# Kernel optimization log

Measured on AMD Instinct MI355X. Metric: run time of the kernel, lower is better.

The kernel has to match this reference:

```python
import math
import jax, jax.numpy as jnp
from jax import lax

D_MODEL = 1024
BATCH = 8
SEQ = 8192
DEPTH = 2

D_FF = 2816
N_EVEN = (DEPTH + 1) // 2
N_ODD = DEPTH // 2
S5_WIDTH = D_MODEL // 2
S5_GROUP = 16
S5_GROUPS = S5_WIDTH // S5_GROUP
S5_STATE = 64
GLA_HEADS = 4
GLA_DK = D_MODEL // 4 // GLA_HEADS
GLA_DV = D_MODEL // 2 // GLA_HEADS
GLA_RANK = 16
GLA_GATE_NORM = 16.0
RET_HEADS = 8
RET_DK = D_MODEL // RET_HEADS
RET_DV = 2 * D_MODEL // RET_HEADS
ROPE_BASE = 10000.0
CHUNK = 64
EPS = 1e-6

AB_IN = S5_WIDTH + 2 * GLA_HEADS * GLA_DK + 2 * GLA_HEADS * GLA_DV + 2 * GLA_RANK
AB_OUT = S5_WIDTH + GLA_HEADS * GLA_DV
RET_IN = 2 * RET_HEADS * RET_DK + 2 * RET_HEADS * RET_DV
RET_OUT = RET_HEADS * RET_DV


def rmsnorm(x, g):
    xf = x.astype(jnp.float32)
    y = xf * lax.rsqrt(jnp.mean(xf * xf, axis=-1, keepdims=True) + EPS)
    return (y * g.astype(jnp.float32)).astype(x.dtype)


def head_rmsnorm(o, g):
    y = o * lax.rsqrt(jnp.mean(o * o, axis=-1, keepdims=True) + EPS)
    return y * g.astype(jnp.float32).reshape(o.shape[-2], o.shape[-1])


def swiglu_ffn(h, w1, w2):
    gate, up = jnp.split(h @ w1, 2, axis=-1)
    return (jax.nn.silu(gate) * up) @ w2


def to_heads(t, n_heads):
    b, l, _ = t.shape
    return t.reshape(b, l, n_heads, -1).transpose(0, 2, 1, 3)


def flip_seq(t):
    return jnp.flip(t, axis=2)


def _complex_affine_combine(e1, e2):
    a1r, a1i, b1r, b1i = e1
    a2r, a2i, b2r, b2i = e2
    return (a2r * a1r - a2i * a1i,
            a2r * a1i + a2i * a1r,
            a2r * b1r - a2i * b1i + b2r,
            a2r * b1i + a2i * b1r + b2i)


def s5_bidirectional(u, lam_re, lam_im, b_re, b_im, c_re, c_im, log_dt, d_skip):
    f32 = jnp.float32
    uf = u.astype(f32)
    seq_len = u.shape[1]
    y = uf * d_skip.astype(f32).reshape(S5_GROUPS, S5_GROUP)
    for direction in range(2):
        lr = jnp.minimum(lam_re[direction].astype(f32), -1e-4)
        li = lam_im[direction].astype(f32)
        dt = jnp.exp(log_dt[direction].astype(f32))[:, None]
        mag = jnp.exp(lr * dt)
        ar = mag * jnp.cos(li * dt)
        ai = mag * jnp.sin(li * dt)
        den = lr * lr + li * li
        cr = ((ar - 1.0) * lr + ai * li) / den
        ci = (ai * lr - (ar - 1.0) * li) / den
        br = b_re[direction].astype(f32)
        bi = b_im[direction].astype(f32)
        bbr = cr[..., None] * br - ci[..., None] * bi
        bbi = cr[..., None] * bi + ci[..., None] * br
        bu_r = jnp.einsum('blgp,gnp->blgn', uf, bbr)
        bu_i = jnp.einsum('blgp,gnp->blgn', uf, bbi)
        a_r = jnp.broadcast_to(ar[None, None], (1, seq_len) + ar.shape)
        a_i = jnp.broadcast_to(ai[None, None], (1, seq_len) + ai.shape)
        _, _, xr, xi = lax.associative_scan(_complex_affine_combine, (a_r, a_i, bu_r, bu_i),
                                            reverse=(direction == 1), axis=1)
        y = y + jnp.einsum('blgn,gpn->blgp', xr, c_re[direction].astype(f32)) \
              - jnp.einsum('blgn,gpn->blgp', xi, c_im[direction].astype(f32))
    return y


def gla_chunked(q, k, v, g, strict):
    b_, h_, l_, dk = q.shape
    dv = v.shape[-1]
    n = l_ // CHUNK
    q = q.reshape(b_, h_, n, CHUNK, dk)
    k = k.reshape(b_, h_, n, CHUNK, dk)
    v = v.reshape(b_, h_, n, CHUNK, dv)
    g = g.reshape(b_, h_, n, CHUNK, dk)
    cum = jnp.cumsum(g, axis=3)
    q_dec = q * jnp.exp(cum)
    k_inv = k * jnp.exp(-cum)
    mask = jnp.tril(jnp.ones((CHUNK, CHUNK), dtype=bool), k=-1 if strict else 0)
    scores = jnp.where(mask, jnp.einsum('bhnid,bhnjd->bhnij', q_dec, k_inv), 0.0)
    o_intra = jnp.einsum('bhnij,bhnjv->bhniv', scores, v)
    last = cum[:, :, :, -1:, :]
    kv = jnp.einsum('bhnjd,bhnjv->bhndv', k * jnp.exp(last - cum), v)
    chunk_decay = jnp.exp(last[:, :, :, 0, :])

    def step(state, inp):
        dec, kv_c = inp
        return dec[..., None] * state + kv_c, state

    _, s_before = lax.scan(step, jnp.zeros((b_, h_, dk, dv), jnp.float32),
                           (jnp.moveaxis(chunk_decay, 2, 0), jnp.moveaxis(kv, 2, 0)))
    s_before = jnp.moveaxis(s_before, 0, 2)
    o_inter = jnp.einsum('bhnid,bhndv->bhniv', q_dec, s_before)
    return (o_intra + o_inter).reshape(b_, h_, l_, dv)


def retention_chunkwise(q, k, v, log_gamma, strict):
    b_, h_, l_, dk = q.shape
    dv = v.shape[-1]
    n = l_ // CHUNK
    q = q.reshape(b_, h_, n, CHUNK, dk)
    k = k.reshape(b_, h_, n, CHUNK, dk)
    v = v.reshape(b_, h_, n, CHUNK, dv)
    idx_i = jnp.arange(CHUNK)
    diff_i = idx_i[:, None] - idx_i[None, :]
    mask = diff_i >= (1 if strict else 0)
    idx = idx_i.astype(jnp.float32)
    diff = jnp.maximum(diff_i, 0).astype(jnp.float32)
    decay_mat = jnp.where(mask[None], jnp.exp(diff[None] * log_gamma[:, None, None]), 0.0)
    scores = jnp.einsum('bhnid,bhnjd->bhnij', q, k) * decay_mat[None, :, None]
    o_intra = jnp.einsum('bhnij,bhnjv->bhniv', scores, v)
    zeta = jnp.exp((CHUNK - 1.0 - idx)[None, :] * log_gamma[:, None])
    xi = jnp.exp((idx + 1.0)[None, :] * log_gamma[:, None])
    kv = jnp.einsum('bhnjd,bhnjv,hj->bhndv', k, v, zeta)
    chunk_decay = jnp.exp(CHUNK * log_gamma)

    def step(state, kv_c):
        return chunk_decay[None, :, None, None] * state + kv_c, state

    _, r_before = lax.scan(step, jnp.zeros((b_, h_, dk, dv), jnp.float32), jnp.moveaxis(kv, 2, 0))
    r_before = jnp.moveaxis(r_before, 0, 2)
    o_inter = jnp.einsum('bhnid,bhndv,hi->bhniv', q, r_before, xi)
    return (o_intra + o_inter).reshape(b_, h_, l_, dv)


def rotary(t):
    dk = t.shape[-1]
    half = dk // 2
    pos = jnp.arange(t.shape[2], dtype=jnp.float32)
    inv = jnp.exp(-math.log(ROPE_BASE) * jnp.arange(half, dtype=jnp.float32) / half)
    ang = pos[:, None] * inv[None, :]
    cos, sin = jnp.cos(ang), jnp.sin(ang)
    t1, t2 = t[..., :half], t[..., half:]
    return jnp.concatenate([t1 * cos - t2 * sin, t1 * sin + t2 * cos], axis=-1)


def s5_gla_mixer(h, w_in, lam_re, lam_im, b_re, b_im, c_re, c_im, log_dt, d_skip, w_glu,
                 w_gk, b_gk, gla_norm, w_out):
    b_, l_, _ = h.shape
    hk = GLA_HEADS * GLA_DK
    hv = GLA_HEADS * GLA_DV
    proj = h @ w_in
    cuts = [S5_WIDTH, S5_WIDTH + hk, S5_WIDTH + 2 * hk, S5_WIDTH + 2 * hk + hv, S5_WIDTH + 2 * hk + 2 * hv]
    u, q, k, v, og, glo = jnp.split(proj, cuts, axis=-1)
    y = s5_bidirectional(u.reshape(b_, l_, S5_GROUPS, S5_GROUP), lam_re, lam_im, b_re, b_im,
                         c_re, c_im, log_dt, d_skip).reshape(b_, l_, S5_WIDTH)
    gy = jax.nn.gelu(y).astype(h.dtype)
    s5_out = gy * jax.nn.sigmoid(gy @ w_glu)
    glo = glo.reshape(b_, l_, 2, GLA_RANK)
    gk = jnp.einsum('blsr,srk->blsk', glo, w_gk) + b_gk
    gk = jax.nn.log_sigmoid(gk.astype(jnp.float32)) / GLA_GATE_NORM
    qh = to_heads(q, GLA_HEADS).astype(jnp.float32) * GLA_DK ** -0.5
    kh = to_heads(k, GLA_HEADS).astype(jnp.float32)
    vh = to_heads(v, GLA_HEADS).astype(jnp.float32)
    gf = to_heads(gk[:, :, 0], GLA_HEADS)
    gb = to_heads(gk[:, :, 1], GLA_HEADS)
    o_f = gla_chunked(qh, kh, vh, gf, strict=False)
    o_b = flip_seq(gla_chunked(flip_seq(qh), flip_seq(kh), flip_seq(vh), flip_seq(gb), strict=True))
    o = head_rmsnorm((o_f + o_b).transpose(0, 2, 1, 3), gla_norm).reshape(b_, l_, hv)
    gla_out = o.astype(h.dtype) * jax.nn.silu(og)
    return jnp.concatenate([s5_out, gla_out], axis=-1) @ w_out


def retention_mixer(h, w_in, ret_norm, w_out):
    b_, l_, _ = h.shape
    hk = RET_HEADS * RET_DK
    hv = RET_HEADS * RET_DV
    q, k, v, og = jnp.split(h @ w_in, [hk, 2 * hk, 2 * hk + hv], axis=-1)
    qh = rotary(to_heads(q, RET_HEADS).astype(jnp.float32))
    kh = rotary(to_heads(k, RET_HEADS).astype(jnp.float32)) * RET_DK ** -0.5
    vh = to_heads(v, RET_HEADS).astype(jnp.float32)
    lg_f = jnp.log1p(-jnp.exp2(-5.0 - jnp.arange(RET_HEADS, dtype=jnp.float32)))
    lg_b = lg_f[::-1]
    o_f = retention_chunkwise(qh, kh, vh, lg_f, strict=False)
    o_b = flip_seq(retention_chunkwise(flip_seq(qh), flip_seq(kh), flip_seq(vh), lg_b, strict=True))
    o = head_rmsnorm((o_f + o_b).transpose(0, 2, 1, 3), ret_norm).reshape(b_, l_, hv)
    return (o.astype(h.dtype) * jax.nn.silu(og)) @ w_out


def setup_inputs(seed: int = 0) -> dict:
    key = jax.random.key(seed)
    ks = jax.random.split(key, 32)
    f32 = jnp.float32

    def nrm(k, shape, scale):
        return jax.random.normal(k, shape, f32) * scale

    def gain(k, shape):
        return 1.0 + 0.02 * jax.random.normal(k, shape, f32)

    n_idx = jnp.arange(S5_STATE, dtype=f32)
    return {
        'x': nrm(ks[0], (BATCH, SEQ, D_MODEL), 1.0),
        'ffn1_norm': gain(ks[1], (DEPTH, D_MODEL)),
        'ffn1_w1': nrm(ks[2], (DEPTH, D_MODEL, 2 * D_FF), D_MODEL ** -0.5),
        'ffn1_w2': nrm(ks[3], (DEPTH, D_FF, D_MODEL), D_FF ** -0.5),
        'mix_norm': gain(ks[4], (DEPTH, D_MODEL)),
        'ffn2_norm': gain(ks[5], (DEPTH, D_MODEL)),
        'ffn2_w1': nrm(ks[6], (DEPTH, D_MODEL, 2 * D_FF), D_MODEL ** -0.5),
        'ffn2_w2': nrm(ks[7], (DEPTH, D_FF, D_MODEL), D_FF ** -0.5),
        'ab_w_in': nrm(ks[8], (N_EVEN, D_MODEL, AB_IN), D_MODEL ** -0.5),
        's5_lambda_re': -0.5 + 0.01 * jax.random.normal(ks[9], (N_EVEN, 2, S5_GROUPS, S5_STATE), f32),
        's5_lambda_im': math.pi * n_idx + 0.01 * jax.random.normal(ks[10], (N_EVEN, 2, S5_GROUPS, S5_STATE), f32),
        's5_b_re': nrm(ks[11], (N_EVEN, 2, S5_GROUPS, S5_STATE, S5_GROUP), (2 * S5_GROUP) ** -0.5),
        's5_b_im': nrm(ks[12], (N_EVEN, 2, S5_GROUPS, S5_STATE, S5_GROUP), (2 * S5_GROUP) ** -0.5),
        's5_c_re': nrm(ks[13], (N_EVEN, 2, S5_GROUPS, S5_GROUP, S5_STATE), (2 * S5_STATE) ** -0.5),
        's5_c_im': nrm(ks[14], (N_EVEN, 2, S5_GROUPS, S5_GROUP, S5_STATE), (2 * S5_STATE) ** -0.5),
        's5_log_dt': jax.random.uniform(ks[15], (N_EVEN, 2, S5_GROUPS), f32, math.log(1e-3), math.log(1e-1)),
        's5_d': nrm(ks[16], (N_EVEN, S5_WIDTH), 1.0),
        's5_w_glu': nrm(ks[17], (N_EVEN, S5_WIDTH, S5_WIDTH), S5_WIDTH ** -0.5),
        'gla_w_gk': nrm(ks[18], (N_EVEN, 2, GLA_RANK, GLA_HEADS * GLA_DK), GLA_RANK ** -0.5),
        'gla_b_gk': nrm(ks[19], (N_EVEN, 2, GLA_HEADS * GLA_DK), 0.1),
        'gla_norm': gain(ks[20], (N_EVEN, GLA_HEADS * GLA_DV)),
        'ab_w_out': nrm(ks[21], (N_EVEN, AB_OUT, D_MODEL), AB_OUT ** -0.5),
        'ret_w_in': nrm(ks[22], (N_ODD, D_MODEL, RET_IN), D_MODEL ** -0.5),
        'ret_norm': gain(ks[23], (N_ODD, RET_OUT)),
# ... rest of the reference not shown
```

## Files before the change

kernel.hip:

```cpp
#include <hip/hip_runtime.h>
#include <hip/hip_cooperative_groups.h>
#include <cstdio>
#include <cstdint>
namespace cg = cooperative_groups;

#ifndef ONE_LAUNCH
#define ONE_LAUNCH 1
#endif

#ifndef PHASE_MASK
#define PHASE_MASK 0xffffffffffull
#endif
#define EN(n) (((PHASE_MASK) >> (n)) & 1ull)
#ifndef PROBE_MASK
#define PROBE_MASK 0ull
#endif
#define LAS __attribute__((address_space(3)))
typedef unsigned short bf16_t;
typedef short bf16x8 __attribute__((ext_vector_type(8)));
typedef float f32x4 __attribute__((ext_vector_type(4)));
typedef float f32x2 __attribute__((ext_vector_type(2)));
typedef unsigned u32x2 __attribute__((ext_vector_type(2)));
typedef unsigned u32x4 __attribute__((ext_vector_type(4)));
__device__ __forceinline__ u32x4 mk4(unsigned a, unsigned b, unsigned c, unsigned d) { return (u32x4){a, b, c, d}; }
// ... 553 lines not shown
#pragma unroll
        for (int ks = 0; ks < 2; ++ks) { const bf16x8 af = frag_tr(kA + ks * 32 * 136 + wid * 16, 136, lane);
#pragma unroll
            for (int nt = 0; nt < 8; ++nt) { const bf16x8 bfr = frag_tr(Vs + ks * 32 * 136 + nt * 16, 136, lane); acc[nt] = __builtin_amdgcn_mfma_f32_16x16x32_bf16(bfr, af, acc[nt], 0, 0, 0); } }
        const int row = wid * 16 + (lane & 15), dir = row >> 6, d = row & 63; bf16_t* out = GST + ((size_t)(((b * 4 + h) * 2 + dir) * 128 + c)) * 8192 + d * 128 + 4 * (lane >> 4);
#pragma unroll
        for (int nt = 0; nt < 8; ++nt) { uint2 w; w.x = pack2(acc[nt][0], acc[nt][1]); w.y = pack2(acc[nt][2], acc[nt][3]); *(uint2*)(out + nt * 16) = w; } }
    lds_barrier();
}

__device__ void phase_gla_b(CP P) {
    bf16_t* GST = (bf16_t*)(P->ws + OFF_GST); const float* GDEC = (const float*)(P->ws + OFF_GDEC);
    for (int idx = obid() * NTHR + otid(); idx < 64 * 1024; idx += gridDim.x * NTHR) {
        const int bhd = idx >> 10, e = (idx & 1023) * 8, d = e >> 7, dir = bhd & 1;
        f32x4 S0 = (f32x4){0.f, 0.f, 0.f, 0.f}, S1 = S0;
        bf16_t* base = GST + ((size_t)bhd * 128) * 8192 + e; const float* dbase = GDEC + ((size_t)bhd * 128) * 64 + d;
#pragma unroll 1
        for (int c0 = 0; c0 < 128; c0 += 8) { uint4 t[8]; float dc[8];
#pragma unroll
            for (int k = 0; k < 8; ++k) { const int c = dir == 0 ? c0 + k : 127 - (c0 + k); t[k] = *(const uint4*)(base + (size_t)c * 8192); dc[k] = dbase[(size_t)c * 64]; }
#pragma unroll
            for (int k = 0; k < 8; ++k) { const int c = dir == 0 ? c0 + k : 127 - (c0 + k);
                uint4 o; o.x = pack2(S0[0], S0[1]); o.y = pack2(S0[2], S0[3]); o.z = pack2(S1[0], S1[1]); o.w = pack2(S1[2], S1[3]); *(uint4*)(base + (size_t)c * 8192) = o;
                S0 = dc[k] * S0 + (f32x4){bflo(t[k].x), bfhi(t[k].x), bflo(t[k].y), bfhi(t[k].y)}; S1 = dc[k] * S1 + (f32x4){bflo(t[k].z), bfhi(t[k].z), bflo(t[k].w), bfhi(t[k].w)}; } }
    }
}

__device__ void gla_c_unit(CP P, int unit, LAS unsigned char* lds) {
    const int c = unit & 127, h = (unit >> 7) & 3, b = unit >> 9, m0 = b * 8192 + c * 64;
    const bf16_t* PQ = (const bf16_t*)(P->ws + OFF_PQ); const bf16_t* GST = (const bf16_t*)(P->ws + OFF_GST); bf16_t* MIX = (bf16_t*)(P->ws + OFF_XN);
    const int tid = otid(), lane = tid & 63, wid = tid >> 6;
    const int t = tid >> 3, d8 = (tid & 7) * 8, v16 = (tid & 7) * 16;
    const uint4 rq = *(const uint4*)(PQ + (size_t)(m0 + t) * 1792 + h * 64 + d8), rk = *(const uint4*)(PQ + (size_t)(m0 + t) * 1792 + 256 + h * 64 + d8);
    const uint4 vr0 = *(const uint4*)(PQ + (size_t)(m0 + t) * 1792 + 512 + h * 128 + v16), vr1 = *(const uint4*)(PQ + (size_t)(m0 + t) * 1792 + 512 + h * 128 + v16 + 8);
    const uint4 ogr0 = *(const uint4*)(PQ + (size_t)(m0 + t) * 1792 + 1024 + h * 128 + v16), ogr1 = *(const uint4*)(PQ + (size_t)(m0 + t) * 1792 + 1024 + h * 128 + v16 + 8);
    uint4 sr[4];
#pragma unroll
    for (int i = 0; i < 4; ++i) { const int idx = tid + i * NTHR, v8 = (idx & 15) * 8, d = (idx >> 4) & 63, dir = idx >> 10;
        sr[i] = *(const uint4*)(GST + ((size_t)(((b * 4 + h) * 2 + dir) * 128 + c)) * 8192 + d * 128 + v8); }
    gla_gates(P, PQ, m0, h, lds);
    LAS float* G = (LAS float*)(lds + 17408);
    LAS bf16_t* Ps = (LAS bf16_t*)lds;
    LAS bf16_t* qf = (LAS bf16_t*)(lds + 51200);
    LAS bf16_t* kf = qf + 64 * 72; LAS bf16_t* qb = kf + 64 * 72; LAS bf16_t* kb = qb + 64 * 72;
    LAS bf16_t* Vs = (LAS bf16_t*)(lds + 88064);
    LAS bf16_t* Ss = (LAS bf16_t*)(lds + 105472);
    { const unsigned qw[4] = {rq.x, rq.y, rq.z, rq.w}, kw[4] = {rk.x, rk.y, rk.z, rk.w};
        unsigned oqf[4], okf[4], oqb[4], okb[4]; float cf[8], cb[8];
#pragma unroll
        for (int q = 0; q < 2; ++q) { const f32x4 a = *(const LAS f32x4*)(G + t * 64 + d8 + q * 4), bb = *(const LAS f32x4*)(G + (64 + t) * 64 + d8 + q * 4);
#pragma unroll
            for (int j = 0; j < 4; ++j) { cf[q * 4 + j] = a[j]; cb[q * 4 + j] = bb[j]; } }
#pragma unroll
        for (int i = 0; i < 4; ++i) { const float cf0 = cf[2 * i], cf1 = cf[2 * i + 1], cb0 = cb[2 * i], cb1 = cb[2 * i + 1];
            const float q0 = bflo(qw[i]) * 0.125f, q1 = bfhi(qw[i]) * 0.125f, k0 = bflo(kw[i]), k1 = bfhi(kw[i]);
            oqf[i] = pack2(q0 * __expf(cf0), q1 * __expf(cf1)); okf[i] = pack2(k0 * __expf(-cf0), k1 * __expf(-cf1));
            oqb[i] = pack2(q0 * __expf(cb0), q1 * __expf(cb1)); okb[i] = pack2(k0 * __expf(-cb0), k1 * __expf(-cb1)); }
        *(LAS u32x4*)(qf + t * 72 + d8) = mk4(oqf[0], oqf[1], oqf[2], oqf[3]); *(LAS u32x4*)(kf + t * 72 + d8) = mk4(okf[0], okf[1], okf[2], okf[3]);
        *(LAS u32x4*)(qb + t * 72 + d8) = mk4(oqb[0], oqb[1], oqb[2], oqb[3]); *(LAS u32x4*)(kb + t * 72 + d8) = mk4(okb[0], okb[1], okb[2], okb[3]);
        *(LAS u32x4*)(Vs + t * 136 + v16) = mk4(vr0.x, vr0.y, vr0.z, vr0.w); *(LAS u32x4*)(Vs + t * 136 + v16 + 8) = mk4(vr1.x, vr1.y, vr1.z, vr1.w); }
#pragma unroll
    for (int i = 0; i < 4; ++i) { const int idx = tid + i * NTHR, v8 = (idx & 15) * 8, d = (idx >> 4) & 63, dir = idx >> 10;
        *(LAS u32x4*)(Ss + (dir * 64 + d) * 136 + v8) = mk4(sr[i].x, sr[i].y, sr[i].z, sr[i].w); }
    lds_barrier();
#pragma unroll
    for (int tl = 0; tl < 2; ++tl) { const int tile = wid * 2 + tl, mi = tile >> 2, ni = tile & 3; f32x4 pf = (f32x4){0.f, 0.f, 0.f, 0.f}, pb = pf;
        pf = mma16(qf + mi * 16 * 72, 72, kf + ni * 16 * 72, 72, 64, pf, lane); pb = mma16(qb + mi * 16 * 72, 72, kb + ni * 16 * 72, 72, 64, pb, lane);
        const int i = mi * 16 + (lane & 15), j0 = ni * 16 + 4 * (lane >> 4); float pv[4];
#pragma unroll
        for (int jj = 0; jj < 4; ++jj) pv[jj] = (j0 + jj <= i) ? pf[jj] : pb[jj];
        *(LAS u32x2*)(Ps + i * 72 + j0) = mk2(pack2(pv[0], pv[1]), pack2(pv[2], pv[3])); }
    lds_barrier();
    { const int mi = wid & 3, nb = (wid >> 2) * 4; LAS float* ost = G; f32x4 acc[4];
#pragma unroll
        for (int nt = 0; nt < 4; ++nt) acc[nt] = (f32x4){0.f, 0.f, 0.f, 0.f};
#pragma unroll
        for (int ks = 0; ks < 2; ++ks) {
            const bf16x8 ap = *(const LAS bf16x8*)(Ps + (mi * 16 + (lane & 15)) * 72 + ks * 32 + (lane >> 4) * 8);
            const bf16x8 af = *(const LAS bf16x8*)(qf + (mi * 16 + (lane & 15)) * 72 + ks * 32 + (lane >> 4) * 8);
            const bf16x8 ab = *(const LAS bf16x8*)(qb + (mi * 16 + (lane & 15)) * 72 + ks * 32 + (lane >> 4) * 8);
#pragma unroll
            for (int nt = 0; nt < 4; ++nt) { const int ni = nb + nt;
                acc[nt] = __builtin_amdgcn_mfma_f32_16x16x32_bf16(frag_tr(Vs + ks * 32 * 136 + ni * 16, 136, lane), ap, acc[nt], 0, 0, 0);
                acc[nt] = __builtin_amdgcn_mfma_f32_16x16x32_bf16(frag_tr(Ss + ks * 32 * 136 + ni * 16, 136, lane), af, acc[nt], 0, 0, 0);
                acc[nt] = __builtin_amdgcn_mfma_f32_16x16x32_bf16(frag_tr(Ss + (64 + ks * 32) * 136 + ni * 16, 136, lane), ab, acc[nt], 0, 0, 0); } }
#pragma unroll
        for (int nt = 0; nt < 4; ++nt) *(LAS f32x4*)(ost + (mi * 16 + (lane & 15)) * 132 + (nb + nt) * 16 + 4 * (lane >> 4)) = acc[nt]; }
    lds_barrier();
    { LAS float* ost = G; float o[16]; float ss = 0.f;
#pragma unroll
        for (int i = 0; i < 4; ++i) { const f32x4 v = *(const LAS f32x4*)(ost + t * 132 + v16 + i * 4); o[4 * i] = v[0]; o[4 * i + 1] = v[1]; o[4 * i + 2] = v[2]; o[4 * i + 3] = v[3]; ss += v[0] * v[0] + v[1] * v[1] + v[2] * v[2] + v[3] * v[3]; }
        ss += __shfl_xor(ss, 1); ss += __shfl_xor(ss, 2); ss += __shfl_xor(ss, 4);
        const float rstd = rsqrtf(ss * (1.0f / 128.0f) + 1e-6f);
        const float* gn = P->in[20] + h * 128 + v16;
        bf16_t* op = MIX + (size_t)(m0 + t) * 1024 + 512 + h * 128 + v16;
#pragma unroll
        for (int hh = 0; hh < 2; ++hh) { const uint4 raw = hh ? ogr1 : ogr0; const unsigned rw[4] = {raw.x, raw.y, raw.z, raw.w}; unsigned ow[4];
#pragma unroll
            for (int i = 0; i < 4; ++i) { const int e = hh * 8 + 2 * i; const float g0 = bflo(rw[i]), g1 = bfhi(rw[i]);
                ow[i] = pack2(o[e] * rstd * gn[e] * silu_f(g0), o[e + 1] * rstd * gn[e + 1] * silu_f(g1)); }
            *(uint4*)(op + hh * 8) = make_uint4(ow[0], ow[1], ow[2], ow[3]); } }
    lds_barrier();
}

__device__ __forceinline__ float ret_lg(int h) {
    float v = -0.0317486983145803f;
    v = h == 1 ? -0.015748356968139168f : v; v = h == 2 ? -0.007843177461025893f : v; v = h == 3 ? -0.003913899321136329f : v; v = h == 4 ? -0.0019550348358033506f : v;
    v = h == 5 ? -0.0009770396478266127f : v; v = h == 6 ? -0.0004884004981088745f : v; v = h == 7 ? -0.0002441704321739145f : v; return v;
}

struct KRaw { uint4 a, b; };
__device__ __forceinline__ KRaw rot_load(const bf16_t* rowp, const float*, const float*, int dq) { KRaw k; k.a = *(const uint4*)(rowp + dq); k.b = *(const uint4*)(rowp + 64 + dq); return k; }
__device__ __forceinline__ void rot_apply(const KRaw& k, float (&r1)[8], float (&r2)[8]) {
    const unsigned aw[4] = {k.a.x, k.a.y, k.a.z, k.a.w}, bw[4] = {k.b.x, k.b.y, k.b.z, k.b.w};
#pragma unroll
    for (int i = 0; i < 8; ++i) { r1[i] = (i & 1) ? bfhi(aw[i >> 1]) : bflo(aw[i >> 1]); r2[i] = (i & 1) ? bfhi(bw[i >> 1]) : bflo(bw[i >> 1]); }
}

__device__ void ret_a_unit(CP P, int hf, int unit, LAS unsigned char* lds) {
    const int sc = unit & 31, h = (unit >> 5) & 7, bl = unit >> 8;
    const bf16_t* PR = (const bf16_t*)(P->ws + OFF_PROJ1); bf16_t* RST = (bf16_t*)(P->ws + OFF_RST);
    const int tid = otid(), lane = tid & 63, wid = tid >> 6;
    const size_t r0 = (size_t)bl * 8192 + sc * 256;
    const float lgf = ret_lg(h), lgb = ret_lg(7 - h);
    LAS bf16_t* kf = (LAS bf16_t*)lds;
    LAS bf16_t* kb = (LAS bf16_t*)(lds + 17408);
    LAS bf16_t* Vs = (LAS bf16_t*)(lds + 34816);
    f32x4 acc[4][8];
#pragma unroll
    for (int a = 0; a < 4; ++a)
#pragma unroll
        for (int n = 0; n < 8; ++n) acc[a][n] = (f32x4){0.f, 0.f, 0.f, 0.f};
    const int mb = (wid >> 1) * 4, nb = (wid & 1) * 8;
    const LAS bf16_t* kA = (mb >= 8) ? kb : kf; const int dt0 = (mb & 7) * 16;
    const int pj = tid >> 3, pdq = (tid & 7) * 8, pv32 = (tid & 7) * 32;
    const bf16_t* kbase = PR + (r0 + pj) * 6144 + 1024 + h * 128; const bf16_t* vbase = PR + (r0 + pj) * 6144 + 2048 + h * 256 + pv32;
    KRaw kr = rot_load(kbase, nullptr, nullptr, pdq);
    uint4 vr[4];
#pragma unroll
    for (int hh = 0; hh < 4; ++hh) vr[hh] = *(const uint4*)(vbase + hh * 8);
    for (int jb = 0; jb < 4; ++jb) {
        { const int j = pj, dq = pdq, J = jb * 64 + j; float r1[8], r2[8];
            rot_apply(kr, r1, r2);
            const float sf = __expf((float)(255 - J) * lgf), sb = __expf((float)J * lgb);
            *(LAS u32x4*)(kf + j * 136 + dq) = mk4(pack2(r1[0] * sf, r1[1] * sf), pack2(r1[2] * sf, r1[3] * sf), pack2(r1[4] * sf, r1[5] * sf), pack2(r1[6] * sf, r1[7] * sf));
            *(LAS u32x4*)(kf + j * 136 + 64 + dq) = mk4(pack2(r2[0] * sf, r2[1] * sf), pack2(r2[2] * sf, r2[3] * sf), pack2(r2[4] * sf, r2[5] * sf), pack2(r2[6] * sf, r2[7] * sf));
            *(LAS u32x4*)(kb + j * 136 + dq) = mk4(pack2(r1[0] * sb, r1[1] * sb), pack2(r1[2] * sb, r1[3] * sb), pack2(r1[4] * sb, r1[5] * sb), pack2(r1[6] * sb, r1[7] * sb));
            *(LAS u32x4*)(kb + j * 136 + 64 + dq) = mk4(pack2(r2[0] * sb, r2[1] * sb), pack2(r2[2] * sb, r2[3] * sb), pack2(r2[4] * sb, r2[5] * sb), pack2(r2[6] * sb, r2[7] * sb));
#pragma unroll
            for (int hh = 0; hh < 4; ++hh) *(LAS u32x4*)(Vs + j * 264 + pv32 + hh * 8) = mk4(vr[hh].x, vr[hh].y, vr[hh].z, vr[hh].w); }
        lds_barrier();
        if (jb < 3) { kr = rot_load(kbase + (size_t)(jb + 1) * 64 * 6144, nullptr, nullptr, pdq);
#pragma unroll
            for (int hh = 0; hh < 4; ++hh) vr[hh] = *(const uint4*)(vbase + (size_t)(jb + 1) * 64 * 6144 + hh * 8); }
#pragma unroll
        for (int ks = 0; ks < 2; ++ks) { bf16x8 af[4];
#pragma unroll
            for (int a = 0; a < 4; ++a) af[a] = frag_tr(kA + ks * 32 * 136 + dt0 + a * 16, 136, lane);
#pragma unroll
            for (int n = 0; n < 8; ++n) { const bf16x8 bfr = frag_tr(Vs + ks * 32 * 264 + (nb + n) * 16, 264, lane);
#pragma unroll
                for (int a = 0; a < 4; ++a) acc[a][n] = __builtin_amdgcn_mfma_f32_16x16x32_bf16(bfr, af[a], acc[a][n], 0, 0, 0); } }
        lds_barrier();
    }
#pragma unroll
    for (int a = 0; a < 4; ++a) { const int row = (mb + a) * 16 + (lane & 15), dir = row >> 7, d = row & 127;
        bf16_t* out = RST + ((size_t)(((bl * 8 + h) * 2 + dir) * 32 + sc)) * 32768 + d * 256 + 4 * (lane >> 4);
#pragma unroll
        for (int n = 0; n < 8; ++n) { uint2 w; w.x = pack2(acc[a][n][0], acc[a][n][1]); w.y = pack2(acc[a][n][2], acc[a][n][3]); *(uint2*)(out + (nb + n) * 16) = w; } }
}

__device__ void phase_ret_b(CP P) {
    bf16_t* RST = (bf16_t*)(P->ws + OFF_RST);
    for (int idx = obid() * NTHR + otid(); idx < 64 * 4096; idx += gridDim.x * NTHR) {
        const int bhd = idx >> 12, e = (idx & 4095) * 8, dir = bhd & 1, h = (bhd >> 1) & 7;
        const float dec = __expf(256.0f * ret_lg(dir == 0 ? h : 7 - h));
        f32x4 S0 = (f32x4){0.f, 0.f, 0.f, 0.f}, S1 = S0;
        bf16_t* base = RST + ((size_t)bhd * 32) * 32768 + e;
#pragma unroll 1
        for (int c0 = 0; c0 < 32; c0 += 8) { uint4 t[8];
#pragma unroll
            for (int k = 0; k < 8; ++k) { const int c = dir == 0 ? c0 + k : 31 - (c0 + k); t[k] = *(const uint4*)(base + (size_t)c * 32768); }
#pragma unroll
            for (int k = 0; k < 8; ++k) { const int c = dir == 0 ? c0 + k : 31 - (c0 + k);
                uint4 o; o.x = pack2(S0[0], S0[1]); o.y = pack2(S0[2], S0[3]); o.z = pack2(S1[0], S1[1]); o.w = pack2(S1[2], S1[3]); *(uint4*)(base + (size_t)c * 32768) = o;
                S0 = dec * S0 + (f32x4){bflo(t[k].x), bfhi(t[k].x), bflo(t[k].y), bfhi(t[k].y)}; S1 = dec * S1 + (f32x4){bflo(t[k].z), bfhi(t[k].z), bflo(t[k].w), bfhi(t[k].w)}; } }
    }
}

__device__ void ret_c_unit(CP P, int hf, int unit, LAS unsigned char* lds) {
    const int rh = (unit >> 3) & 1, ur = (unit & 7) | ((unit >> 4) << 3), sc = ur & 31, h = (ur >> 5) & 7, bl = ur >> 8;
    const bf16_t* PR = (const bf16_t*)(P->ws + OFF_PROJ1); const bf16_t* RST = (const bf16_t*)(P->ws + OFF_RST);
    const float* cs = (const float*)(P->ws + OFF_ROPE); const float* sn = cs + 8192 * 64;
    const int tid = otid(), lane = tid & 63, wid = tid >> 6;
    const size_t r0 = (size_t)bl * 8192 + sc * 256;
    const float lgf = ret_lg(h), lgb = ret_lg(7 - h);
    LAS bf16_t* qs = (LAS bf16_t*)lds;
    LAS bf16_t* ks = (LAS bf16_t*)(lds + 34816);
    LAS bf16_t* Ps = (LAS bf16_t*)(lds + 52224);
    LAS bf16_t* Vs = (LAS bf16_t*)(lds + 70656);
    LAS float* red = (LAS float*)(lds + 104448);
    LAS bf16_t* qx = ks;
#pragma unroll
    for (int rep = 0; rep < 2; ++rep) { const int i = (tid >> 3) + rep * 64, dq = (tid & 7) * 8, I = rh * 128 + i;
        const KRaw q_ = rot_load(PR + (r0 + I) * 6144 + h * 128, nullptr, nullptr, dq);
        *(LAS u32x4*)(qs + i * 136 + dq) = mk4(q_.a.x, q_.a.y, q_.a.z, q_.a.w); *(LAS u32x4*)(qs + i * 136 + 64 + dq) = mk4(q_.b.x, q_.b.y, q_.b.z, q_.b.w); }
    f32x4 acc[2][8];
#pragma unroll
    for (int r = 0; r < 2; ++r)
#pragma unroll
        for (int n = 0; n < 8; ++n) acc[r][n] = (f32x4){0.f, 0.f, 0.f, 0.f};
    const int mi2 = (wid & 3) * 2, nb = (wid >> 2) * 8;
    const int pj = tid >> 3, pdq = (tid & 7) * 8, pv32 = (tid & 7) * 32;
    const bf16_t* kbase = PR + (r0 + pj) * 6144 + 1024 + h * 128; const bf16_t* vbase = PR + (r0 + pj) * 6144 + 2048 + h * 256 + pv32;
    KRaw kr = rot_load(kbase, cs + (sc * 256 + pj) * 64, sn + (sc * 256 + pj) * 64, pdq);
    uint4 vr[4];
#pragma unroll
    for (int hh = 0; hh < 4; ++hh) vr[hh] = *(const uint4*)(vbase + hh * 8);
    uint4 st[4];
    const bf16_t* sbase = RST + ((size_t)((bl * 8 + h) * 2) * 32 + sc) * 32768;
    for (int kb = 0; kb < 4; ++kb) {
        { const int j = pj, dq = pdq;
            *(LAS u32x4*)(ks + j * 136 + dq) = mk4(kr.a.x, kr.a.y, kr.a.z, kr.a.w); *(LAS u32x4*)(ks + j * 136 + 64 + dq) = mk4(kr.b.x, kr.b.y, kr.b.z, kr.b.w);
#pragma unroll
            for (int hh = 0; hh < 4; ++hh) *(LAS u32x4*)(Vs + j * 264 + pv32 + hh * 8) = mk4(vr[hh].x, vr[hh].y, vr[hh].z, vr[hh].w); }
        lds_barrier();
        if (kb < 3) { const int J = (kb + 1) * 64 + pj; kr = rot_load(kbase + (size_t)(kb + 1) * 64 * 6144, cs + (sc * 256 + J) * 64, sn + (sc * 256 + J) * 64, pdq);
#pragma unroll
            for (int hh = 0; hh < 4; ++hh) vr[hh] = *(const uint4*)(vbase + (size_t)(kb + 1) * 64 * 6144 + hh * 8); }
        else {
#pragma unroll
            for (int i = 0; i < 4; ++i) { const int idx = tid + i * NTHR, v8 = (idx & 31) * 8, dd = idx >> 5; st[i] = *(const uint4*)(sbase + dd * 256 + v8); } }
#pragma unroll
        for (int tr = 0; tr < 2; ++tr)
#pragma unroll
            for (int tc = 0; tc < 2; ++tc) { const int ti = mi2 + tr, tj = (wid >> 2) * 2 + tc; f32x4 s = (f32x4){0.f, 0.f, 0.f, 0.f};
                s = mma16(qs + ti * 16 * 136, 136, ks + tj * 16 * 136, 136, 128, s, lane);
                const int i = ti * 16 + (lane & 15), j0 = tj * 16 + 4 * (lane >> 4), I = rh * 128 + i; float pv[4];
#pragma unroll
                for (int jj = 0; jj < 4; ++jj) { const int df = I - (kb * 64 + j0 + jj); const float dm = df >= 0 ? __expf((float)df * lgf) : __expf((float)(-df) * lgb); pv[jj] = s[jj] * dm; }
                *(LAS u32x2*)(Ps + i * 72 + j0) = mk2(pack2(pv[0], pv[1]), pack2(pv[2], pv[3])); }
        lds_barrier();
#pragma unroll
        for (int k2 = 0; k2 < 2; ++k2) { bf16x8 af[2], bfr[8];
#pragma unroll
            for (int r = 0; r < 2; ++r) af[r] = *(const LAS bf16x8*)(Ps + ((mi2 + r) * 16 + (lane & 15)) * 72 + k2 * 32 + (lane >> 4) * 8);
#pragma unroll
            for (int n = 0; n < 8; ++n) bfr[n] = frag_tr(Vs + k2 * 32 * 264 + (nb + n) * 16, 264, lane);
#pragma unroll
            for (int r = 0; r < 2; ++r)
#pragma unroll
                for (int n = 0; n < 8; ++n) acc[r][n] = __builtin_amdgcn_mfma_f32_16x16x32_bf16(bfr[n], af[r], acc[r][n], 0, 0, 0); }
        lds_barrier();
    }
    uint2 ogr[2][8];
#pragma unroll
    for (int r = 0; r < 2; ++r) { const bf16_t* ogp = PR + (r0 + rh * 128 + (mi2 + r) * 16 + (lane & 15)) * 6144 + 4096 + h * 256 + 4 * (lane >> 4);
#pragma unroll
        for (int n = 0; n < 8; ++n) ogr[r][n] = *(const uint2*)(ogp + (nb + n) * 16); }
    for (int sl = 0; sl < 4; ++sl) { const int dir = sl >> 1, dh = sl & 1;
        if (dh == 0) { const int i = tid >> 2, c32 = (tid & 3) * 32, I = rh * 128 + i; const float xs = dir == 0 ? __expf((float)(I + 1) * lgf) : __expf((float)(256 - I) * lgb);
#pragma unroll
            for (int hh = 0; hh < 4; ++hh) { const u32x4 w = *(const LAS u32x4*)(qs + i * 136 + c32 + hh * 8);
                *(LAS u32x4*)(qx + i * 136 + c32 + hh * 8) = mk4(pack2(bflo(w[0]) * xs, bfhi(w[0]) * xs), pack2(bflo(w[1]) * xs, bfhi(w[1]) * xs), pack2(bflo(w[2]) * xs, bfhi(w[2]) * xs), pack2(bflo(w[3]) * xs, bfhi(w[3]) * xs)); } }
#pragma unroll
        for (int i = 0; i < 4; ++i) { const int idx = tid + i * NTHR, v8 = (idx & 31) * 8, dd = idx >> 5; *(LAS u32x4*)(Vs + dd * 264 + v8) = mk4(st[i].x, st[i].y, st[i].z, st[i].w); }
        lds_barrier();
        if (sl < 3) { const int nd = (sl + 1) >> 1, nh = (sl + 1) & 1; const bf16_t* sp = sbase + (size_t)nd * 32 * 32768 + (size_t)nh * 64 * 256;
#pragma unroll
            for (int i = 0; i < 4; ++i) { const int idx = tid + i * NTHR, v8 = (idx & 31) * 8, dd = idx >> 5; st[i] = *(const uint4*)(sp + dd * 256 + v8); } }
#pragma unroll
        for (int k2 = 0; k2 < 2; ++k2) { bf16x8 af[2], bfr[8];
#pragma unroll
            for (int r = 0; r < 2; ++r) af[r] = *(const LAS bf16x8*)(qx + ((mi2 + r) * 16 + (lane & 15)) * 136 + dh * 64 + k2 * 32 + (lane >> 4) * 8);
#pragma unroll
            for (int n = 0; n < 8; ++n) bfr[n] = frag_tr(Vs + k2 * 32 * 264 + (nb + n) * 16, 264, lane);
#pragma unroll
            for (int r = 0; r < 2; ++r)
#pragma unroll
                for (int n = 0; n < 8; ++n) acc[r][n] = __builtin_amdgcn_mfma_f32_16x16x32_bf16(bfr[n], af[r], acc[r][n], 0, 0, 0); }
        lds_barrier();
    }
    { float ss[2];
#pragma unroll
        for (int r = 0; r < 2; ++r) { ss[r] = 0.f;
#pragma unroll
            for (int n = 0; n < 8; ++n) ss[r] += acc[r][n][0] * acc[r][n][0] + acc[r][n][1] * acc[r][n][1] + acc[r][n][2] * acc[r][n][2] + acc[r][n][3] * acc[r][n][3];
            ss[r] += __shfl_xor(ss[r], 16); ss[r] += __shfl_xor(ss[r], 32);
            if ((lane >> 4) == 0) red[((mi2 + r) * 16 + (lane & 15)) * 2 + (wid >> 2)] = ss[r]; }
        lds_barrier();
#pragma unroll
        for (int r = 0; r < 2; ++r) { const int i = (mi2 + r) * 16 + (lane & 15);
            const float rstd = rsqrtf((red[i * 2] + red[i * 2 + 1]) * (1.0f / 256.0f) + 1e-6f);
            const float* gn = P->in[23] + h * 256 + 4 * (lane >> 4);
            bf16_t* op = (bf16_t*)(P->ws + OFF_OBUF) + (r0 + rh * 128 + i) * 2048 + h * 256 + 4 * (lane >> 4);
#pragma unroll
            for (int n = 0; n < 8; ++n) { const int v = (nb + n) * 16; const uint2 og = ogr[r][n]; const f32x4 g4 = *(const f32x4*)(gn + v);
                uint2 w; w.x = pack2(acc[r][n][0] * rstd * g4[0] * silu_f(bflo(og.x)), acc[r][n][1] * rstd * g4[1] * silu_f(bfhi(og.x)));
                w.y = pack2(acc[r][n][2] * rstd * g4[2] * silu_f(bflo(og.y)), acc[r][n][3] * rstd * g4[3] * silu_f(bfhi(og.y)));
                *(uint2*)(op + v) = w; } } }
    lds_barrier();
}

__device__ __forceinline__ void grid_barrier(unsigned* cnt, unsigned target) {
    asm volatile("s_waitcnt vmcnt(0)" ::: "memory");
    __syncthreads();
    if (threadIdx.x == 0) {
        __builtin_amdgcn_fence(__ATOMIC_RELEASE, "agent");
        asm volatile("s_waitcnt vmcnt(0)" ::: "memory");
        (void)__hip_atomic_fetch_add(cnt, 1u, __ATOMIC_RELAXED, __HIP_MEMORY_SCOPE_AGENT);
        unsigned spins = 0;
        while (__hip_atomic_load(cnt, __ATOMIC_RELAXED, __HIP_MEMORY_SCOPE_AGENT) < target) { __builtin_amdgcn_s_sleep(2); if (++spins > (1u << 24)) break; }
        __builtin_amdgcn_fence(__ATOMIC_ACQUIRE, "agent");
        asm volatile("s_waitcnt vmcnt(0)" ::: "memory");
    }
    __syncthreads();
}

__global__ void __launch_bounds__(NTHR, 2) mega(Params Pval, int ph0, int ph1) {
    extern __shared__ __attribute__((aligned(16))) unsigned char lds_raw[];
    LAS unsigned char* lds = (LAS unsigned char*)lds_raw;
    unsigned nbar = 0;
    for (int ph = ph0; ph < ph1; ++ph) {
        CP P = (CP)__builtin_amdgcn_kernarg_segment_ptr(); asm volatile("" : "+s"(P));
        unsigned char* ws = P->ws;
        bf16_t* XN = (bf16_t*)(ws + OFF_XN); bf16_t* ACT = (bf16_t*)(ws + OFF_ACT); float* X = P->out;
        if (ph == 1 || ph == 4 || ph == 11 || ph == 14 || ph == 17 || ph == 28) continue;
        const int reps = (((unsigned long long)(PROBE_MASK) >> ph) & 1ull) ? 2 : 1;
        for (int rep = 0; rep < reps; ++rep) {
        float* SSQ = (float*)(ws + OFF_SSQ); bf16_t* XB2 = (bf16_t*)(ws + OFF_XB2);
        int ffn = -1, sub = 0;
        if (ph >= 2 && ph <= 3) { ffn = 0; sub = ph - 1; } else if (ph >= 12 && ph <= 13) { ffn = 1; sub = ph - 11; }
        else if (ph >= 15 && ph <= 16) { ffn = 2; sub = ph - 14; } else if (ph >= 29 && ph <= 30) { ffn = 3; sub = ph - 28; }
        if (ph == 0) { if (EN(0)) phase_prologue(P, lds); }
        else if (ffn >= 0) {
            const float* xin = (ffn == 0) ? P->in[0] : X;
            const float* ssin = SSQ + (size_t)(ffn == 0 ? 0 : ffn == 1 ? 2 : ffn == 2 ? 3 : 5) * SSN;
            if (sub == 1) { if (EN(2)) { if (ffn == 0) phase_kmat(P);
                pg8::Gemm g{ffn == 1 ? XB2 : XN, (const bf16_t*)(ws + OFF_W1 + (size_t)ffn * SZ_W1), 1024, 1024, 1024, 256, 22, 1, 0, 0}; EpiSwiGLU e{ACT, ssin}; pg8::gemm_phase(lds, g, e); } }
            else { if (EN(3)) { pg8::Gemm g{ACT, (const bf16_t*)(ws + OFF_W2 + (size_t)ffn * SZ_W2), 2816, 2816, 2816, 256, 4, 1, 0, 0};
                float* ssout = SSQ + (size_t)(ffn == 0 ? 1 : ffn == 1 ? 3 : 4) * SSN;
                if (ffn == 3) { EpiResid<false> e{xin, X, nullptr, nullptr, 0.5f}; pg8::gemm_phase(lds, g, e); }
                else { EpiResid<true> e{xin, X, XN, ssout, 0.5f}; pg8::gemm_phase(lds, g, e); } } }
        }
        else if (ph == 5) { if (EN(4)) { pg8::Gemm g{XN, (const bf16_t*)(ws + OFF_WIN0), 1024, 1024, 1024, 256, 9, 1, 0, 0}; EpiWin0 e{(bf16_t*)(ws + OFF_AS5), (bf16_t*)(ws + OFF_PQ), SSQ + SSN}; pg8::gemm_phase(lds, g, e); } }
        else if (ph == 6) { if (EN(5)) {
            if (EN(16)) { pg8::Gemm g{(const bf16_t*)(ws + OFF_AS5), (const bf16_t*)(ws + OFF_H), 1280, 1024, 1024, 4, 1, 32, (size_t)1024 * 1280, (size_t)256 * 1024}; EpiS5E e{(float*)(ws + OFF_E)}; pg8::gemm_phase(lds, g, e); }
            __syncthreads();
            if (EN(17)) for (int u = obid(); u < 4096; u += gridDim.x) gla_a_unit(P, u, lds);
        } }
        else if (ph == 7) { if (EN(6)) { phase_s5_scan(P); phase_gla_b(P); } }
        else if (ph == 8) { if (EN(7)) {
            if (EN(18)) { pg8::Gemm g{(const bf16_t*)(ws + OFF_AS5), (const bf16_t*)(ws + OFF_KG), 1280, 1280, 1280, 4, 4, 32, (size_t)1024 * 1280, (size_t)1024 * 1280}; EpiS5Y e{(bf16_t*)(ws + OFF_GY)}; pg8::gemm_phase(lds, g, e); }
            __syncthreads();
            if (EN(19)) for (int u = obid(); u < 4096; u += gridDim.x) gla_c_unit(P, u, lds);
        } }
        else if (ph == 9) { if (EN(8)) { pg8::Gemm g{(const bf16_t*)(ws + OFF_GY), (const bf16_t*)(ws + OFF_WGLU), 512, 512, 512, 256, 2, 1, 0, 0}; EpiGLU e{(const bf16_t*)(ws + OFF_GY), XN}; pg8::gemm_phase(lds, g, e); } }
        else if (ph == 10) { if (EN(9)) { pg8::Gemm g{XN, (const bf16_t*)(ws + OFF_WOUT0), 1024, 1024, 1024, 256, 4, 1, 0, 0}; EpiResid<true> e{X, X, XB2, SSQ + 2 * SSN, 1.0f}; pg8::gemm_phase(lds, g, e); } }
        else if (ph >= 18 && ph <= 27) {
            const int hf = (ph - 18) / 5, s = (ph - 18) % 5;
            if (s == 0) { if (EN(10)) { pg8::Gemm g{XN + (size_t)hf * 32768 * 1024, (const bf16_t*)(ws + OFF_WIN1), 1024, 1024, 1024, 128, 24, 1, 0, 0}; EpiRetIn e{(bf16_t*)(ws + OFF_PROJ1), 6144, SSQ + 4 * SSN + (size_t)hf * 32768 * 16, (const float*)(ws + OFF_ROPE), (const float*)(ws + OFF_ROPE) + 8192 * 64, hf * 32768}; pg8::gemm_phase(lds, g, e); } }
            else if (s == 1) { if (EN(11)) for (int u = obid(); u < 1024; u += gridDim.x) ret_a_unit(P, hf, u, lds); }
            else if (s == 2) { if (EN(12)) phase_ret_b(P); }
            else if (s == 3) { if (EN(13)) for (int u = obid(); u < 2048; u += gridDim.x) ret_c_unit(P, hf, u, lds); }
            else { if (EN(14)) { pg8::Gemm g{(const bf16_t*)(ws + OFF_OBUF), (const bf16_t*)(ws + OFF_WOUT1), 2048, 2048, 2048, 128, 4, 1, 0, 0};
                float* Xh = X + (size_t)hf * 32768 * 1024; EpiResid<true> e{Xh, Xh, XN + (size_t)hf * 32768 * 1024, SSQ + 5 * SSN + (size_t)hf * 32768 * 16, 1.0f}; pg8::gemm_phase(lds, g, e); } }
        }
        else if (ph == 31) { if (EN(15)) phase_norm<true>(X, P->in[25], nullptr, nullptr, X, 0, (int)gridDim.x, 0, 65536); }
        if (rep + 1 < reps) __syncthreads();
        }
        if (ph + 1 < ph1) { if (ph == 0) cg::this_grid().sync();
            else { ++nbar; grid_barrier((unsigned*)(P->ws + OFF_BAR), nbar * gridDim.x); } }
    }
}

extern "C" void kernel_launch(void* const* d_in, const int* in_sizes, int n_in, void* d_out, int out_size, void* d_ws, size_t ws_size, hipStream_t stream) {
    static int inited = 0;
    if (!inited) { (void)hipFuncSetAttribute((const void*)mega, hipFuncAttributeMaxDynamicSharedMemorySize, LDS_BYTES); inited = 1; }
    Params p{};
    for (int i = 0; i < 26; ++i) p.in[i] = (const float*)d_in[i];
    p.out = (float*)d_out; p.ws = (unsigned char*)d_ws;
    if (ws_size < OFF_R + 770 * MiB) fprintf(stderr, "kernel_launch: workspace too small (%zu)\n", ws_size);
    const int grid = 256;
#if ONE_LAUNCH
    (void)hipMemsetAsync((unsigned char*)d_ws + OFF_BAR, 0, 256, stream);
    int ph0 = 0, ph1 = NPHASE; void* args[] = {&p, &ph0, &ph1};
    hipError_t e = hipLaunchCooperativeKernel((const void*)mega, dim3(grid), dim3(NTHR), args, LDS_BYTES, stream);
    if (e != hipSuccess) fprintf(stderr, "cooperative launch failed: %s\n", hipGetErrorString(e));
#else
    for (int ph = 0; ph < NPHASE; ++ph) hipLaunchKernelGGL(mega, dim3(grid), dim3(NTHR), LDS_BYTES, stream, p, ph, ph + 1);
#endif
}
```

Measured before the change: 8.167 ms.

## Replace flat grid barrier with hierarchical per-XCD two-level barrier

Replaces the single global atomic counter barrier with a two-level barrier. Blocks first arrive on a per-XCD counter, and only the last arriver per XCD signals a top-level counter. Others spin on a per-XCD generation word, which is meant to cut cross-die atomic contention on the barrier line. Per-XCD block counts are discovered at startup through registration counters, which adds timeout logic, a larger memset and a small LDS slot. The LDS slot is assumed to be free at the end of the buffer.

```diff
diff --git a/kernel.hip b/kernel.hip
--- a/kernel.hip
+++ b/kernel.hip
@@ -879,17 +879,56 @@
     lds_barrier();
 }
 
-__device__ __forceinline__ void grid_barrier(unsigned* cnt, unsigned target) {
+#define XB_TMO      128
+#define XB_XCNT(j)  (256  + 64 * (j))
+#define XB_XSUB(j)  (1280 + 64 * (j))
+#define XB_XGEN(j)  (2304 + 64 * (j))
+#define XB_TOP      3328
+#define XB_TOPGEN   3392
+#define XCD_BAR_WORDS 3456
+#define XB_SPIN_CAP (1u << 18)
+__device__ __forceinline__ unsigned xb_ld(unsigned* p)              { return __hip_atomic_load(p, __ATOMIC_RELAXED, __HIP_MEMORY_SCOPE_AGENT); }
+__device__ __forceinline__ unsigned xb_add(unsigned* p, unsigned v) { return __hip_atomic_fetch_add(p, v, __ATOMIC_RELAXED, __HIP_MEMORY_SCOPE_AGENT); }
+__device__ __forceinline__ unsigned xb_xcc_id() { return (unsigned)__builtin_amdgcn_s_getreg((3 << 11) | 20) & 0xFu; }
+#define XB_SPIN(cond, bar) do { unsigned _sp = 0; while (cond) { __builtin_amdgcn_s_sleep(1); \
+    if ((++_sp & 255u) == 0u) { if (xb_ld(&(bar)[XB_TMO])) break; if (_sp > XB_SPIN_CAP) { atomicAdd(&(bar)[XB_TMO], 1u); break; } } } } while (0)
+__device__ __forceinline__ void xcd_barrier_complete(unsigned* bar, unsigned x, unsigned& nloc, unsigned& nx) {
+    const unsigned G = gridDim.x * gridDim.y * gridDim.z;
+    unsigned sum, cnt, mine, sp = 0u;
+    for (;;) {
+        sum = 0u; cnt = 0u; mine = 0u;
+#pragma unroll
+        for (unsigned j = 0; j < 16; ++j) { const unsigned c = xb_ld(&bar[XB_XCNT(j)]); sum += c; cnt += (c > 0u) ? 1u : 0u; mine = (j == x) ? c : mine; }
+        if (sum == G) break;
+        __builtin_amdgcn_s_sleep(1);
+        if ((++sp & 255u) == 0u) { if (xb_ld(&bar[XB_TMO])) break; if (sp > XB_SPIN_CAP) { atomicAdd(&bar[XB_TMO], 1u); break; } }
+    }
+    nloc = mine > 0u ? mine : 1u; nx = cnt > 0u ? cnt : 1u;
+}
+__device__ __forceinline__ void xcd_barrier(unsigned* bar, unsigned x, volatile LAS unsigned* st) {
     asm volatile("s_waitcnt vmcnt(0)" ::: "memory");
     __syncthreads();
     if (threadIdx.x == 0) {
-        __builtin_amdgcn_fence(__ATOMIC_RELEASE, "agent");
-        asm volatile("s_waitcnt vmcnt(0)" ::: "memory");
-        (void)__hip_atomic_fetch_add(cnt, 1u, __ATOMIC_RELAXED, __HIP_MEMORY_SCOPE_AGENT);
-        unsigned spins = 0;
-        while (__hip_atomic_load(cnt, __ATOMIC_RELAXED, __HIP_MEMORY_SCOPE_AGENT) < target) { __builtin_amdgcn_s_sleep(2); if (++spins > (1u << 24)) break; }
-        __builtin_amdgcn_fence(__ATOMIC_ACQUIRE, "agent");
-        asm volatile("s_waitcnt vmcnt(0)" ::: "memory");
+        __builtin_amdgcn_s_waitcnt(0);
+        unsigned nloc = st[0], nx = st[1];
+        if (nloc == 0u) { xcd_barrier_complete(bar, x, nloc, nx); st[0] = nloc; st[1] = nx; }
+        const unsigned old = xb_add(&bar[XB_XSUB(x)], 1u);
+        const unsigned gen = old / nloc;
+        if (old + 1u == (gen + 1u) * nloc) {
+            __builtin_amdgcn_fence(__ATOMIC_RELEASE, "agent");
+            asm volatile("s_waitcnt vmcnt(0)" ::: "memory");
+            const unsigned og = xb_add(&bar[XB_TOP], 1u);
+            const unsigned tg = og / nx;
+            if (og + 1u == (tg + 1u) * nx) xb_add(&bar[XB_TOPGEN], 1u);
+            else XB_SPIN(xb_ld(&bar[XB_TOPGEN]) == tg, bar);
+            __builtin_amdgcn_fence(__ATOMIC_ACQUIRE, "agent");
+            xb_add(&bar[XB_XGEN(x)], 1u);
+            asm volatile("s_waitcnt vmcnt(0)" ::: "memory");
+        } else {
+            XB_SPIN(xb_ld(&bar[XB_XGEN(x)]) == gen, bar);
+            __builtin_amdgcn_fence(__ATOMIC_ACQUIRE, "agent");
+            asm volatile("s_waitcnt vmcnt(0)" ::: "memory");
+        }
     }
     __syncthreads();
 }
@@ -897,7 +936,10 @@
 __global__ void __launch_bounds__(NTHR, 2) mega(Params Pval, int ph0, int ph1) {
     extern __shared__ __attribute__((aligned(16))) unsigned char lds_raw[];
     LAS unsigned char* lds = (LAS unsigned char*)lds_raw;
-    unsigned nbar = 0;
+    volatile LAS unsigned* xb_st = (volatile LAS unsigned*)(lds + LDS_BYTES - 16);
+    unsigned xb_x = 0;
+    if (ph1 - ph0 > 1) { if (threadIdx.x == 0) { xb_st[0] = 0u; xb_st[1] = 0u; } __syncthreads();
+        xb_x = xb_xcc_id(); if (threadIdx.x == 0) (void)xb_add((unsigned*)(Pval.ws + OFF_BAR) + XB_XCNT(xb_x), 1u); }
     for (int ph = ph0; ph < ph1; ++ph) {
         CP P = (CP)__builtin_amdgcn_kernarg_segment_ptr(); asm volatile("" : "+s"(P));
         unsigned char* ws = P->ws;
@@ -947,7 +989,7 @@
         if (rep + 1 < reps) __syncthreads();
         }
         if (ph + 1 < ph1) { if (ph == 0) cg::this_grid().sync();
-            else { ++nbar; grid_barrier((unsigned*)(P->ws + OFF_BAR), nbar * gridDim.x); } }
+            else xcd_barrier((unsigned*)(P->ws + OFF_BAR), xb_x, xb_st); }
     }
 }
 
@@ -960,7 +1002,7 @@
     if (ws_size < OFF_R + 770 * MiB) fprintf(stderr, "kernel_launch: workspace too small (%zu)\n", ws_size);
     const int grid = 256;
 #if ONE_LAUNCH
-    (void)hipMemsetAsync((unsigned char*)d_ws + OFF_BAR, 0, 256, stream);
+    (void)hipMemsetAsync((unsigned char*)d_ws + OFF_BAR, 0, 16384, stream);
     int ph0 = 0, ph1 = NPHASE; void* args[] = {&p, &ph0, &ph1};
     hipError_t e = hipLaunchCooperativeKernel((const void*)mega, dim3(grid), dim3(NTHR), args, LDS_BYTES, stream);
     if (e != hipSuccess) fprintf(stderr, "cooperative launch failed: %s\n", hipGetErrorString(e));
```

Result: faster. 7.929 ms (-2.9%).
